# Kernel optimization log

Measured on AMD Instinct MI355X. Metric: run time of the kernel, lower is better.

## Reference

```python
"""Hybrid residual block for a chunk-causal streaming encoder (Hymba-style parallel head groups).

Each layer: h = RMSNorm(x); one combined input projection produces, for two parallel head groups,
  - multi-scale pooling mixer (PoolFormer style): value path (POOL_WIDTH) + SiLU gate path (POOL_WIDTH)
  - chunked attention with clipped relative-position bias (U2 / streaming Conformer style):
    q, k, v (ATTN_WIDTH each) + SiLU gate path (ATTN_WIDTH)
Branch outputs are gated, concatenated over head groups, passed through one output projection
and added to the residual stream. A final RMSNorm is applied after the stack.

Inputs:  x (BATCH, SEQ, D_MODEL) float32 plus per-layer parameters (leading DEPTH axis).
Output:  (BATCH, SEQ, D_MODEL).
"""
import math
import jax, jax.numpy as jnp
from jax import lax

D_MODEL = 1024
BATCH = 8
SEQ = 8192
DEPTH = 1

CHUNK = 64
MIX_WIDTH = D_MODEL
POOL_WIDTH = MIX_WIDTH // 2
ATTN_WIDTH = MIX_WIDTH - POOL_WIDTH
POOL_WINDOWS = (2, 4, 8, 16)
N_POOL_GROUPS = len(POOL_WINDOWS)
POOL_GROUP_DIM = POOL_WIDTH // N_POOL_GROUPS
HEAD_DIM = 64
N_HEADS = ATTN_WIDTH // HEAD_DIM
LEFT_CHUNKS = 8
BAND = (LEFT_CHUNKS + 1) * CHUNK
MAX_REL = 64
N_REL = 2 * MAX_REL + 1
IN_PROJ_WIDTH = 2 * POOL_WIDTH + 4 * ATTN_WIDTH
EPS = 1e-6
MASK_VALUE = -1e30


def rms_norm(x, g):
    xf = x.astype(jnp.float32)
    y = xf * lax.rsqrt(jnp.mean(xf * xf, axis=-1, keepdims=True) + EPS)
    return (y * g.astype(jnp.float32)).astype(x.dtype)


def multiscale_pool(v, pool_w, pool_scale):
    """Causal multi-scale pooling mixer. v: (B, S, POOL_WIDTH) -> (B, S, POOL_WIDTH)."""
    S = v.shape[1]
    vf = v.astype(jnp.float32)
    cs = jnp.pad(jnp.cumsum(vf, axis=1), ((0, 0), (1, 0), (0, 0)))
    t = jnp.arange(S)
    diffs = []
    for gi, w in enumerate(POOL_WINDOWS):
        sl = slice(gi * POOL_GROUP_DIM, (gi + 1) * POOL_GROUP_DIM)
        cs_g = cs[..., sl]
        lo = jnp.maximum(t + 1 - w, 0)
        win_sum = cs_g[:, 1:] - jnp.take(cs_g, lo, axis=1)
        count = (t + 1 - lo).astype(jnp.float32)[None, :, None]
        diffs.append(win_sum / count - vf[..., sl])
    d = jnp.stack(diffs, axis=2)
    y = jnp.einsum('bsgc,gcd->bsgd', d, pool_w.astype(jnp.float32))
    y = y.reshape(y.shape[0], S, POOL_WIDTH) * pool_scale.astype(jnp.float32)
    return y.astype(v.dtype)


def chunked_rel_attention(q, k, v, rel_bias):
    """Chunk-causal banded attention. q,k,v: (B, S, H, Dh); each chunk reads itself + LEFT_CHUNKS previous chunks."""
    B, S, H, Dh = q.shape
    n_chunks = S // CHUNK
    pad = LEFT_CHUNKS * CHUNK
    kp = jnp.pad(k, ((0, 0), (pad, 0), (0, 0), (0, 0)))
    vp = jnp.pad(v, ((0, 0), (pad, 0), (0, 0), (0, 0)))
    qc = jnp.moveaxis(q.reshape(B, n_chunks, CHUNK, H, Dh), 1, 0)
    i = jnp.arange(CHUNK)
    j = jnp.arange(BAND)
    rel = j[None, :] - pad - i[:, None]
    rel_idx = jnp.clip(rel, -MAX_REL, MAX_REL) + MAX_REL
    bias = rel_bias.astype(jnp.float32)[:, rel_idx]
    scale = 1.0 / math.sqrt(Dh)

    def one_chunk(args):
        c, qb = args
        start = c * CHUNK
        kb = lax.dynamic_slice_in_dim(kp, start, BAND, axis=1)
        vb = lax.dynamic_slice_in_dim(vp, start, BAND, axis=1)
        s = jnp.einsum('bqhd,bkhd->bhqk', qb, kb).astype(jnp.float32) * scale + bias[None]
        valid = (start + j - pad) >= 0
        s = jnp.where(valid[None, None, None, :], s, MASK_VALUE)
        p = jax.nn.softmax(s, axis=-1)
        return jnp.einsum('bhqk,bkhd->bqhd', p.astype(vb.dtype), vb)

    out = lax.map(one_chunk, (jnp.arange(n_chunks), qc))
    return jnp.moveaxis(out, 0, 1).reshape(B, S, H * Dh)


def setup_inputs(seed: int = 0) -> dict:
    key = jax.random.key(seed)
    ks = jax.random.split(key, 9)
    x = jax.random.normal(ks[0], (BATCH, SEQ, D_MODEL), jnp.float32)
    norm_gain = 1.0 + 0.02 * jax.random.normal(ks[1], (DEPTH, D_MODEL), jnp.float32)
    w_in = jax.random.normal(ks[2], (DEPTH, D_MODEL, IN_PROJ_WIDTH), jnp.float32) * D_MODEL ** -0.5
    pool_w = jax.random.normal(ks[3], (DEPTH, N_POOL_GROUPS, POOL_GROUP_DIM, POOL_GROUP_DIM), jnp.float32) * POOL_GROUP_DIM ** -0.5
    pool_scale = 1.0 + 0.02 * jax.random.normal(ks[4], (DEPTH, POOL_WIDTH), jnp.float32)
    rel_bias = 0.5 * jax.random.normal(ks[5], (DEPTH, N_HEADS, N_REL), jnp.float32)
    w_out = jax.random.normal(ks[6], (DEPTH, MIX_WIDTH, D_MODEL), jnp.float32) * MIX_WIDTH ** -0.5
    final_norm_gain = 1.0 + 0.02 * jax.random.normal(ks[7], (D_MODEL,), jnp.float32)
    return {"x": x, "norm_gain": norm_gain, "w_in": w_in, "pool_w": pool_w,
            "pool_scale": pool_scale, "rel_bias": rel_bias, "w_out": w_out,
            "final_norm_gain": final_norm_gain}


def reference(x, norm_gain, w_in, pool_w, pool_scale, rel_bias, w_out, final_norm_gain):
    B, S, _ = x.shape
    for layer in range(DEPTH):
        h = rms_norm(x, norm_gain[layer])
        proj = jnp.einsum('bsd,de->bse', h, w_in[layer])
        o = 0
        pool_v = proj[..., o:o + POOL_WIDTH]; o += POOL_WIDTH
        pool_g = proj[..., o:o + POOL_WIDTH]; o += POOL_WIDTH
        q = proj[..., o:o + ATTN_WIDTH]; o += ATTN_WIDTH
        k = proj[..., o:o + ATTN_WIDTH]; o += ATTN_WIDTH
        v = proj[..., o:o + ATTN_WIDTH]; o += ATTN_WIDTH
        attn_g = proj[..., o:o + ATTN_WIDTH]
        y_pool = multiscale_pool(pool_v, pool_w[layer], pool_scale[layer]) * jax.nn.silu(pool_g)
        qh = q.reshape(B, S, N_HEADS, HEAD_DIM)
        kh = k.reshape(B, S, N_HEADS, HEAD_DIM)
        vh = v.reshape(B, S, N_HEADS, HEAD_DIM)
        y_attn = chunked_rel_attention(qh, kh, vh, rel_bias[layer]) * jax.nn.silu(attn_g)
        y = jnp.concatenate([y_pool, y_attn], axis=-1)
        x = x + jnp.einsum('bse,ed->bsd', y, w_out[layer])
    return rms_norm(x, final_norm_gain)
```

## Files before the change

### kernel.hip

```cpp
#include <hip/hip_runtime.h>
#include <hip/hip_cooperative_groups.h>
#include <cstdio>
#include <cstdint>
__device__ __forceinline__ float xsum32(float v) { auto rr = __builtin_amdgcn_permlane32_swap(__builtin_bit_cast(unsigned, v), __builtin_bit_cast(unsigned, v), false, false); return __builtin_bit_cast(float, (unsigned)rr[0]) + __builtin_bit_cast(float, (unsigned)rr[1]); }
__device__ __forceinline__ float xmax32(float v) { auto rr = __builtin_amdgcn_permlane32_swap(__builtin_bit_cast(unsigned, v), __builtin_bit_cast(unsigned, v), false, false); return fmaxf(__builtin_bit_cast(float, (unsigned)rr[0]), __builtin_bit_cast(float, (unsigned)rr[1])); }
__device__ __forceinline__ float xsum16(float v) { auto rr = __builtin_amdgcn_permlane16_swap(__builtin_bit_cast(unsigned, v), __builtin_bit_cast(unsigned, v), false, false); return __builtin_bit_cast(float, (unsigned)rr[0]) + __builtin_bit_cast(float, (unsigned)rr[1]); }
namespace pg8 {
#define PG8_LAS __attribute__((address_space(3)))
typedef unsigned short bf16_t;
typedef short bf16x8 __attribute__((ext_vector_type(8)));
typedef float f32x4 __attribute__((ext_vector_type(4)));
typedef unsigned u32x4 __attribute__((ext_vector_type(4)));
constexpr int BM = 256, BK = 64, HALF = 128, HTB = HALF * BK * 2  , STAGE_BYTES = 8 * HTB, NXCD = 8, WGM = 8;

__host__ __device__ __forceinline__ int lds_byte(int r, int c) { const int st = (r >> 4) * 2 + (c >> 5), rr = r & 15, cc = c & 31, ob = rr * 64 + cc * 2; return st * 1024 + (ob ^ (((ob >> 9) & 1) << 5)); }
__host__ __device__ __forceinline__ void stage_rc(int b, int& R, int& C) { const int st = b / 1024, sb = b % 1024, swz = sb ^ (((sb >> 9) & 1) << 5); R = (st >> 1) * 16 + swz / 64; C = (st & 1) * 32 + (swz % 64) / 2; }
__host__ __device__ __forceinline__ int perm32(int rho) { const int n = rho >> 4, i = rho & 15; return 8 * (i >> 2) + 4 * n + (i & 3); }

struct Unit { int pm, pn; };
struct Gemm { const bf16_t* A; const bf16_t* Bt; int M, N, K; };

struct StaticOrder {
    int nM, nN, nwg, G, c;
    __host__ __device__ void init(int M, int N, int G_, int c_) { nM = M / BM; nN = N / BM; nwg = nM * nN; G = G_; c = c_; }
    __host__ __device__ bool next(int i, Unit& u) const {
        const long L = (long)i * G + c; if (L >= nwg) return false;
        int wgid = (int)L; { const int q = nwg / NXCD, r = nwg % NXCD, xcd = wgid % NXCD, off = wgid / NXCD; wgid = (xcd < r ? xcd * (q + 1) : r * (q + 1) + (xcd - r) * q) + off; }
        const int nig = WGM * nN, gid = wgid / nig, fm = gid * WGM, gsz = (nM - fm) < WGM ? (nM - fm) : WGM;
        u.pm = fm + ((wgid % nig) % gsz); u.pn = (wgid % nig) / gsz; return true;
    }
    __device__ __forceinline__ void a_ready(const Unit&) const {}
    __device__ __forceinline__ void done(const Unit&) const {}
};

__device__ __forceinline__ unsigned cvt_pk_bf16(float lo, float hi) { unsigned r; asm volatile("v_cvt_pk_bf16_f32 %0, %1, %2" : "=v"(r) : "v"(lo), "v"(hi)); return r; }
__device__ __forceinline__ unsigned short bf16_1(float v) { return (unsigned short)(cvt_pk_bf16(v, v) & 0xffffu); }
struct EpiProj {
    static constexpr bool PERM = true, AFTER_DRAIN = false;
    bf16_t* P; bf16_t* KF; bf16_t* VF;
    __device__ __forceinline__ void operator()(const f32x4 (&acc)[2][2][4][2], const Unit& u, int wr, int wc, int fr, int fq) const {
        const int row0 = u.pm * BM + wr * 64 + fr, col0 = u.pn * BM + wc * 32 + 8 * fq;
        if (u.pn == 6 || u.pn == 7) {
            const int b = row0 >> 13, s0 = row0 & 8191;
#pragma unroll
            for (int ai = 0; ai < 2; ++ai)
#pragma unroll
                for (int m = 0; m < 4; ++m) { const int s = s0 + ai * HALF + m * 16;
#pragma unroll
                    for (int bj = 0; bj < 2; ++bj) { const int ck = col0 - 1536 + bj * HALF, h = ck >> 6, d0 = ck & 63;
                        const size_t idx = ((((((size_t)(b * 8 + h) * 256 + (s >> 5)) * 4 + (d0 >> 4)) * 2 + ((d0 >> 3) & 1)) * 32 + (s & 31))) * 8;
                        const f32x4 v0 = acc[ai][bj][m][0], v1 = acc[ai][bj][m][1];
                        u32x4 w; w.x = cvt_pk_bf16(v0[0], v0[1]); w.y = cvt_pk_bf16(v0[2], v0[3]); w.z = cvt_pk_bf16(v1[0], v1[1]); w.w = cvt_pk_bf16(v1[2], v1[3]);
                        *(u32x4*)(KF + idx) = w; } }
        } else if (u.pn == 8 || u.pn == 9) {
            const int b = row0 >> 13, s0 = row0 & 8191;
#pragma unroll
            for (int ai = 0; ai < 2; ++ai)
#pragma unroll
                for (int m = 0; m < 4; ++m) { const int s = s0 + ai * HALF + m * 16;
                    const int sj = ((s >> 3) & 1) * 4 + (s & 3), shi = (s >> 2) & 1, ss2 = (s >> 4) & 1, sblk = s >> 5;
#pragma unroll
                    for (int bj = 0; bj < 2; ++bj) { const int cv = col0 - 2048 + bj * HALF, h = cv >> 6, d0 = cv & 63;
                        bf16_t* base = VF + (((((((size_t)(b * 8 + h) * 256 + sblk) * 2 + ss2) * 2 + (d0 >> 5)) * 2 + shi) * 32 + (d0 & 31))) * 8 + sj;
#pragma unroll
                        for (int n = 0; n < 2; ++n)
#pragma unroll
                            for (int e = 0; e < 4; ++e) base[(4 * n + e) * 8] = bf16_1(acc[ai][bj][m][n][e]); } }
        } else {
#pragma unroll
            for (int ai = 0; ai < 2; ++ai)
#pragma unroll
                for (int m = 0; m < 4; ++m) { bf16_t* rowp = P + (size_t)(row0 + ai * HALF + m * 16) * 3072 + col0;
#pragma unroll
                    for (int bj = 0; bj < 2; ++bj) { const f32x4 v0 = acc[ai][bj][m][0], v1 = acc[ai][bj][m][1];
                        u32x4 w; w.x = cvt_pk_bf16(v0[0], v0[1]); w.y = cvt_pk_bf16(v0[2], v0[3]); w.z = cvt_pk_bf16(v1[0], v1[1]); w.w = cvt_pk_bf16(v1[2], v1[3]);
                        *(u32x4*)(rowp + bj * HALF) = w; } }
        }
    }
};
struct EpiOut {
    static constexpr bool PERM = false, AFTER_DRAIN = false;
    const float* X; float* O; unsigned long long* rowacc; const float* gain;
    __device__ __forceinline__ void operator()(f32x4 (&acc)[2][2][4][2], const Unit& u, int wr, int wc, int fr, int fq) const {
        const int row0 = u.pm * BM + wr * 64 + fr, col0 = u.pn * BM + wc * 32 + 4 * fq;
#pragma unroll
        for (int ai = 0; ai < 2; ++ai)
#pragma unroll
            for (int m = 0; m < 4; ++m) { const int row = row0 + ai * HALF + m * 16; const size_t off = (size_t)row * 1024 + col0; float ss = 0.f;
#pragma unroll
                for (int bj = 0; bj < 2; ++bj)
#pragma unroll
                    for (int n = 0; n < 2; ++n) { const f32x4 xv = *(const f32x4*)(X + off + bj * HALF + n * 16); const f32x4 o = xv + acc[ai][bj][m][n];
                        acc[ai][bj][m][n] = o; ss += (o[0] * o[0] + o[1] * o[1]) + (o[2] * o[2] + o[3] * o[3]); }
                ss = xsum16(ss); ss = xsum32(ss);
                if (fq == 0) { const unsigned long long q = (unsigned long long)(ss * 1048576.0f + 0.5f);
                    (void)__hip_atomic_fetch_add(rowacc + row, (q << 8) | 1ull, __ATOMIC_RELAXED, __HIP_MEMORY_SCOPE_AGENT); } }
        f32x4 gv[2][2];
#pragma unroll
        for (int bj = 0; bj < 2; ++bj)
#pragma unroll
            for (int n = 0; n < 2; ++n) gv[bj][n] = *(const f32x4*)(gain + col0 + bj * HALF + n * 16);
        unsigned long long w[8];
        { unsigned sp = 0;
          for (;;) { bool ok = true;
#pragma unroll
              for (int t = 0; t < 8; ++t) { w[t] = __hip_atomic_load(rowacc + row0 + (t >> 2) * HALF + (t & 3) * 16, __ATOMIC_RELAXED, __HIP_MEMORY_SCOPE_AGENT); ok = ok && ((w[t] & 255ull) == 16ull); }
              if (__builtin_amdgcn_ballot_w64(!ok) == 0ull) break;
              __builtin_amdgcn_s_sleep(1); if (++sp > (1u << 20)) break; } }
#pragma unroll
        for (int ai = 0; ai < 2; ++ai)
#pragma unroll
            for (int m = 0; m < 4; ++m) { const int t = ai * 4 + m; const int row = row0 + ai * HALF + m * 16; const size_t off = (size_t)row * 1024 + col0;
                const float tot = (float)(w[t] >> 8) * (1.0f / 1048576.0f);
                const float rstd = 1.0f / sqrtf(tot * (1.f / 1024.f) + 1e-6f);
#pragma unroll
                for (int bj = 0; bj < 2; ++bj)
#pragma unroll
                    for (int n = 0; n < 2; ++n) __builtin_nontemporal_store(acc[ai][bj][m][n] * rstd * gv[bj][n], (f32x4*)(O + off + bj * HALF + n * 16)); }
    }
};
template <class Epi, class Sched, bool ALIGN_EPI = false, bool SP2 = false>
__device__ __forceinline__ void gemm_phase(PG8_LAS unsigned char* lds, const Gemm g, const Sched& S, const Epi& E, int wave_in) {
    int wv_ = wave_in; asm volatile("" : "+s"(wv_));
    int tid_ = (int)__builtin_amdgcn_mbcnt_hi(~0u, __builtin_amdgcn_mbcnt_lo(~0u, 0u)) + 64 * wv_; asm volatile("" : "+v"(tid_));
    const int tid = tid_, wid = __builtin_amdgcn_readfirstlane(tid >> 6), lane = tid & 63, wr = wid >> 2, wc = wid & 3, fr = lane & 15, fq = lane >> 4;
    const int K = g.K, nt = K / BK;
    unsigned voffA[2], voffB[2];
#pragma unroll
    for (int i = 0; i < 2; ++i) { int R, C; stage_rc(tid * 16 + i * 8192, R, C); const int Rb = Epi::PERM ? ((R & ~31) + perm32(R & 31)) : R;
        voffA[i] = (unsigned)(R * K + C) * 2u; voffB[i] = (unsigned)(Rb * K + C) * 2u; }
    const size_t kstep = (size_t)(BK * 2);
    const size_t hstep = (size_t)HALF * K * 2;
    const size_t tstep = 2 * hstep;
    const unsigned ldsw = (unsigned)wid * 1024u;
    const int aoff = lds_byte(wr * 64 + fr, fq * 8), boff = lds_byte(wc * 32 + fr, fq * 8);
#define PG8_SA(b, h) (((b) * 2 + (h)) * HTB)
#define PG8_SB(b, h) ((4 + (b) * 2 + (h)) * HTB)
#define PG8_STAGE(bufoff, gbase, voff) do { _Pragma("unroll") for (int _i = 0; _i < 2; ++_i) \
        __builtin_amdgcn_global_load_lds((const unsigned*)((const char*)(gbase) + (voff)[_i]), (PG8_LAS unsigned*)(lds + (bufoff) + ldsw + _i * 8192), 16, 0, 0); } while (0)
#define PG8_LDA(dst, b, h) do { _Pragma("unroll") for (int m = 0; m < 4; ++m) _Pragma("unroll") for (int k = 0; k < 2; ++k) dst[m][k] = *(const PG8_LAS bf16x8*)(lds + PG8_SA(b, h) + aoff + m * 2048 + k * 1024); } while (0)
#define PG8_LDB(dst, b, h) do { _Pragma("unroll") for (int n = 0; n < 2; ++n) _Pragma("unroll") for (int k = 0; k < 2; ++k) dst[n][k] = *(const PG8_LAS bf16x8*)(lds + PG8_SB(b, h) + boff + n * 2048 + k * 1024); } while (0)
#define PG8_MMA(ai, bj, At, Bt) do { __builtin_amdgcn_s_setprio(1); _Pragma("unroll") for (int m = 0; m < 4; ++m) _Pragma("unroll") for (int n = 0; n < 2; ++n) _Pragma("unroll") for (int k = 0; k < 2; ++k) \
        acc[ai][bj][m][n] = __builtin_amdgcn_mfma_f32_16x16x32_bf16(Bt[n][k], At[m][k], acc[ai][bj][m][n], 0, 0, 0); __builtin_amdgcn_s_setprio(0); } while (0)
#define PG8_WAIT_V(n) asm volatile("s_waitcnt vmcnt(" #n ")" ::: "memory")
#define PG8_WAIT_L(n) asm volatile("s_waitcnt lgkmcnt(" #n ")" ::: "memory")
#define PG8_BAR __builtin_amdgcn_s_barrier()
#define PG8_SCHED __builtin_amdgcn_sched_barrier(0)
    Unit cur, nxt; int ui = 0;
    if (!S.next(0, cur)) return;
    f32x4 acc[2][2][4][2];
#pragma unroll
    for (int a = 0; a < 2; ++a)
#pragma unroll
        for (int b = 0; b < 2; ++b)
#pragma unroll
            for (int m = 0; m < 4; ++m)
#pragma unroll
                for (int n = 0; n < 2; ++n) acc[a][b][m][n] = (f32x4){0.f, 0.f, 0.f, 0.f};
    bf16x8 At[4][2], B0[2][2], B1[2][2];
    const char* cA = (const char*)g.A + (size_t)cur.pm * tstep; const char* cB = (const char*)g.Bt + (size_t)cur.pn * tstep;
    S.a_ready(cur);
    if constexpr (SP2) {
        PG8_STAGE(PG8_SB(0, 0), cB, voffB); PG8_STAGE(PG8_SB(0, 1), cB + hstep, voffB); PG8_STAGE(PG8_SA(0, 0), cA, voffA); PG8_STAGE(PG8_SA(0, 1), cA + hstep, voffA);
        if (wr == 1) PG8_BAR;
        PG8_WAIT_V(2); PG8_BAR;
        PG8_STAGE(PG8_SB(1, 0), cB + kstep, voffB); PG8_STAGE(PG8_SA(1, 0), cA + kstep, voffA); PG8_STAGE(PG8_SB(1, 1), cB + hstep + kstep, voffB);
        PG8_WAIT_V(6); PG8_BAR;
    } else {
        PG8_STAGE(PG8_SB(0, 0), cB, voffB); PG8_STAGE(PG8_SA(0, 0), cA, voffA); PG8_STAGE(PG8_SB(0, 1), cB + hstep, voffB); PG8_STAGE(PG8_SA(0, 1), cA + hstep, voffA);
        if (wr == 1) PG8_BAR;
        PG8_WAIT_V(4); PG8_BAR;
        PG8_STAGE(PG8_SB(1, 0), cB + kstep, voffB); PG8_STAGE(PG8_SA(1, 0), cA + kstep, voffA); PG8_STAGE(PG8_SB(1, 1), cB + hstep + kstep, voffB);
        PG8_WAIT_V(6); PG8_BAR;
    }
    for (;;) {
        const bool has_next = S.next(ui + 1, nxt);
        const char* nA = has_next ? (const char*)g.A + (size_t)nxt.pm * tstep : cA; const char* nB = has_next ? (const char*)g.Bt + (size_t)nxt.pn * tstep : cB;
        for (int t = 0; t < nt; t += 2) {
            const bool last = (t == nt - 2);
            const char* a1 = cA + (size_t)(t + 1) * kstep;
            const char* a2 = last ? nA : cA + (size_t)(t + 2) * kstep; const char* b2 = last ? nB : cB + (size_t)(t + 2) * kstep;
            const char* a3 = a2 + kstep; const char* b3 = b2 + kstep;
            if (last && has_next) S.a_ready(nxt);
            if constexpr (SP2) {
            PG8_LDB(B0, 0, 0); PG8_LDB(B1, 0, 1); PG8_SCHED; PG8_LDA(At, 0, 0); PG8_STAGE(PG8_SA(1, 1), a1 + hstep, voffA);
            PG8_WAIT_V(8); PG8_WAIT_L(0); PG8_BAR; PG8_MMA(0, 0, At, B0); PG8_MMA(0, 1, At, B1); PG8_BAR; PG8_SCHED;
            PG8_LDA(At, 0, 1); PG8_STAGE(PG8_SB(0, 0), b2, voffB); PG8_STAGE(PG8_SB(0, 1), b2 + hstep, voffB); PG8_STAGE(PG8_SA(0, 0), a2, voffA);
            PG8_WAIT_V(8); PG8_WAIT_L(0); PG8_BAR; PG8_MMA(1, 0, At, B0); PG8_MMA(1, 1, At, B1); PG8_BAR; PG8_SCHED;
            PG8_LDB(B0, 1, 0); PG8_LDB(B1, 1, 1); PG8_SCHED; PG8_LDA(At, 1, 0); PG8_STAGE(PG8_SA(0, 1), a2 + hstep, voffA);
            PG8_WAIT_V(8); PG8_WAIT_L(0); PG8_BAR; PG8_MMA(0, 0, At, B0); PG8_MMA(0, 1, At, B1); PG8_BAR; PG8_SCHED;
            PG8_LDA(At, 1, 1); PG8_STAGE(PG8_SB(1, 0), b3, voffB); PG8_STAGE(PG8_SB(1, 1), b3 + hstep, voffB); PG8_STAGE(PG8_SA(1, 0), a3, voffA);
            PG8_WAIT_V(8); PG8_WAIT_L(0); PG8_BAR; PG8_MMA(1, 0, At, B0); PG8_MMA(1, 1, At, B1); PG8_BAR; PG8_SCHED;
            } else {
            PG8_LDB(B0, 0, 0); PG8_SCHED; PG8_LDA(At, 0, 0); PG8_STAGE(PG8_SA(1, 1), a1 + hstep, voffA);
            PG8_WAIT_L(8); PG8_BAR; PG8_WAIT_L(0); PG8_MMA(0, 0, At, B0); PG8_BAR; PG8_SCHED;
            PG8_LDB(B1, 0, 1); PG8_STAGE(PG8_SB(0, 0), b2, voffB);
            PG8_BAR; PG8_WAIT_L(0); PG8_MMA(0, 1, At, B1); PG8_BAR;
            PG8_LDA(At, 0, 1); PG8_STAGE(PG8_SA(0, 0), a2, voffA);
            PG8_BAR; PG8_WAIT_L(0); PG8_MMA(1, 0, At, B0); PG8_BAR; PG8_SCHED;
            PG8_STAGE(PG8_SB(0, 1), b2 + hstep, voffB);
            PG8_WAIT_V(6); PG8_BAR; PG8_MMA(1, 1, At, B1); PG8_BAR;
            PG8_LDB(B0, 1, 0); PG8_SCHED; PG8_LDA(At, 1, 0); PG8_STAGE(PG8_SA(0, 1), a2 + hstep, voffA);
            PG8_WAIT_L(8); PG8_BAR; PG8_WAIT_L(0); PG8_MMA(0, 0, At, B0); PG8_BAR; PG8_SCHED;
            PG8_LDB(B1, 1, 1); PG8_STAGE(PG8_SB(1, 0), b3, voffB);
            PG8_BAR; PG8_WAIT_L(0); PG8_MMA(0, 1, At, B1); PG8_BAR;
            PG8_LDA(At, 1, 1); PG8_STAGE(PG8_SA(1, 0), a3, voffA);
            PG8_BAR; PG8_WAIT_L(0); PG8_MMA(1, 0, At, B0); PG8_BAR; PG8_SCHED;
// ... 69 lines not shown
template <bool POOLF> __device__ __forceinline__ void p0_transpose_item(const float* W, int K, int N, bf16* WT, LAS float* scr, int item, int lane) {
    const int nblk = N / 32, kb = item / nblk, nb = item % nblk, k0 = 64 * kb, n0 = 32 * nb;
#pragma unroll 8
    for (int i = 0; i < 32; ++i) { const int kk = 2 * i + (lane >> 5); scr[kk * 33 + (lane & 31)] = W[(size_t)(k0 + kk) * N + n0 + (lane & 31)]; }
    asm volatile("s_waitcnt lgkmcnt(0)" ::: "memory");
    const int c = lane & 7;
#pragma unroll
    for (int j = 0; j < 4; ++j) { const int n = (lane >> 3) + 8 * j; const LAS float* s = scr + (8 * c) * 33 + n;
        u32x4 o; o.x = pk2(s[0 * 33], s[1 * 33]); o.y = pk2(s[2 * 33], s[3 * 33]); o.z = pk2(s[4 * 33], s[5 * 33]); o.w = pk2(s[6 * 33], s[7 * 33]);
        if (POOLF) { const int k = k0 + 8 * c, nn = n0 + n; *(u32x4*)(WT + (size_t)(((((k >> 4) * 4 + (nn >> 5)) * 2 + ((k >> 3) & 1)) * 32 + (nn & 31)) * 8)) = o; }
        else *(u32x4*)(WT + (size_t)(n0 + n) * K + k0 + 8 * c) = o; }
    asm volatile("s_waitcnt lgkmcnt(0)" ::: "memory");
}

typedef unsigned v4u __attribute__((ext_vector_type(4)));
#define XB_TMO      128
#define XB_XCNT(j)  (256  + 64 * (j))
#define XB_XSUB(j)  (1280 + 64 * (j))
#define XB_XGEN(j)  (2304 + 64 * (j))
#define XB_TOP      3328
#define XB_TOPGEN   3392
#define XCD_BAR_WORDS 3456
#define XB_SPIN_CAP (1u << 18)

__device__ __forceinline__ unsigned xb_ld(unsigned* p)              { return __hip_atomic_load(p, __ATOMIC_RELAXED, __HIP_MEMORY_SCOPE_AGENT); }
__device__ __forceinline__ unsigned xb_add(unsigned* p, unsigned v) { return __hip_atomic_fetch_add(p, v, __ATOMIC_RELAXED, __HIP_MEMORY_SCOPE_AGENT); }
__device__ __forceinline__ unsigned xb_xcc_id() { return (unsigned)__builtin_amdgcn_s_getreg((3 << 11) | 20) & 0xFu; }
#define XB_SPIN(cond, bar) do { unsigned _sp = 0; while (cond) { __builtin_amdgcn_s_sleep(1); \
    if ((++_sp & 255u) == 0u) { if (xb_ld(&(bar)[XB_TMO])) break; if (_sp > XB_SPIN_CAP) { atomicAdd(&(bar)[XB_TMO], 1u); break; } } } } while (0)

struct XcdBarrier {
    unsigned* bar; unsigned x;
    volatile LAS unsigned* st;
};

__device__ __forceinline__ XcdBarrier xcd_barrier_post(unsigned* bar, volatile LAS unsigned* st) {
    XcdBarrier b; b.bar = bar; b.x = xb_xcc_id(); b.st = st;
    if (threadIdx.x == 0) (void)xb_add(&bar[XB_XCNT(b.x)], 1u);
    return b;
}
__device__ __forceinline__ void xcd_barrier_complete(unsigned* bar, unsigned x, unsigned& nloc, unsigned& nx) {
    const unsigned G = gridDim.x * gridDim.y * gridDim.z;
    unsigned sum, cnt, mine, sp = 0u;
    for (;;) {
        sum = 0u; cnt = 0u; mine = 0u;
#pragma unroll
        for (unsigned j = 0; j < 16; ++j) { const unsigned c = xb_ld(&bar[XB_XCNT(j)]); sum += c; cnt += (c > 0u) ? 1u : 0u; mine = (j == x) ? c : mine; }
        if (sum == G) break;
        __builtin_amdgcn_s_sleep(1);
        if ((++sp & 255u) == 0u) { if (xb_ld(&bar[XB_TMO])) break; if (sp > XB_SPIN_CAP) { atomicAdd(&bar[XB_TMO], 1u); break; } }
    }
    nloc = mine > 0u ? mine : 1u; nx = cnt > 0u ? cnt : 1u;
}

__device__ __forceinline__ void xcd_barrier(const XcdBarrier& b) {
    asm volatile("s_waitcnt vmcnt(0)" ::: "memory");
    __syncthreads();
    if (threadIdx.x == 0) {
        unsigned* bar = b.bar;
        __builtin_amdgcn_s_waitcnt(0);
        unsigned nloc = b.st[0], nx = b.st[1];
        if (nloc == 0u) { xcd_barrier_complete(bar, b.x, nloc, nx); b.st[0] = nloc; b.st[1] = nx; }
        const unsigned old = xb_add(&bar[XB_XSUB(b.x)], 1u);
        const unsigned gen = old / nloc;
        if (old + 1u == (gen + 1u) * nloc) {
            __builtin_amdgcn_fence(__ATOMIC_RELEASE, "agent");
            asm volatile("s_waitcnt vmcnt(0)" ::: "memory");
            const unsigned og = xb_add(&bar[XB_TOP], 1u);
            const unsigned tg = og / nx;
            if (og + 1u == (tg + 1u) * nx) xb_add(&bar[XB_TOPGEN], 1u);
            else XB_SPIN(xb_ld(&bar[XB_TOPGEN]) == tg, bar);
            __builtin_amdgcn_fence(__ATOMIC_ACQUIRE, "agent");
            xb_add(&bar[XB_XGEN(b.x)], 1u);
            asm volatile("s_waitcnt vmcnt(0)" ::: "memory");
        } else {
            XB_SPIN(xb_ld(&bar[XB_XGEN(b.x)]) == gen, bar);
            __builtin_amdgcn_fence(__ATOMIC_ACQUIRE, "agent");
            asm volatile("s_waitcnt vmcnt(0)" ::: "memory");
        }
    }
    __syncthreads();
}

__device__ __forceinline__ int lane_id() { int l = (int)__builtin_amdgcn_mbcnt_hi(~0u, __builtin_amdgcn_mbcnt_lo(~0u, 0u)); asm volatile("" : "+v"(l)); return l; }
struct Args { const float* x; const float* norm_gain; const float* w_in; const float* pool_w; const float* pool_scale; const float* rel_bias; const float* w_out; const float* fgain; float* out; unsigned char* ws; };

constexpr int PROW = 272;
constexpr int WREG = 12800;
struct Gates { u32x2 g[8]; };
__device__ __forceinline__ void gate_load(Gates& G, const bf16* gbase, int lane) {
    const unsigned goff = (unsigned)((lane >> 4) * NPROJ + 4 * (lane & 15));
#pragma unroll
    for (int it = 0; it < 8; ++it) G.g[it] = *(const u32x2*)(gbase + (goff + (unsigned)(4 * it * NPROJ)));
}
template <bool SCALE> __device__ __forceinline__ void epi_tile(LAS unsigned char* wl, const f32x16& v0, const f32x16& v1, float mul, const Gates& G, bf16* ybase, const float* scale, int lane) {
    LAS unsigned char* wp = wl + (lane & 31) * PROW + (lane >> 5) * 16;
#pragma unroll
    for (int i4 = 0; i4 < 4; ++i4) {
        *(LAS f32x4*)(wp + i4 * 32) = (f32x4){v0[4 * i4] * mul, v0[4 * i4 + 1] * mul, v0[4 * i4 + 2] * mul, v0[4 * i4 + 3] * mul};
        *(LAS f32x4*)(wp + 128 + i4 * 32) = (f32x4){v1[4 * i4] * mul, v1[4 * i4 + 1] * mul, v1[4 * i4 + 2] * mul, v1[4 * i4 + 3] * mul};
    }
    const int rr = lane >> 4, piece = lane & 15;
    const unsigned yoff = (unsigned)(rr * DM + 4 * piece);
    f32x4 s = (f32x4){1.f, 1.f, 1.f, 1.f};
    if (SCALE) s = *(const f32x4*)(scale + 4 * piece);
#pragma unroll
    for (int it = 0; it < 8; ++it) { const int row = 4 * it + rr;
        const f32x4 x = *(const LAS f32x4*)(wl + row * PROW + piece * 16);
        const u32x2 gw = G.g[it];
        const float o0 = x[0] * s[0] * silu_f(bf_lo(gw.x)), o1 = x[1] * s[1] * silu_f(bf_hi(gw.x)), o2 = x[2] * s[2] * silu_f(bf_lo(gw.y)), o3 = x[3] * s[3] * silu_f(bf_hi(gw.y));
        u32x2 ow; ow.x = pkbf(o0, o1); ow.y = pkbf(o2, o3); *(u32x2*)(ybase + (yoff + (unsigned)(4 * it * DM))) = ow; }
}
template <int W> __device__ __forceinline__ bf16x8 pool_window(const LAS unsigned char* rp, float inv) {
    float sum[8], own[8];
#pragma unroll
    for (int e = 0; e < 8; ++e) { sum[e] = 0.f; own[e] = 0.f; }
#pragma unroll
    for (int i = 0; i < W; ++i) {
        const u32x4 w = *(const LAS u32x4*)(rp - i * PROW);
        const float f[8] = {bf_lo(w.x), bf_hi(w.x), bf_lo(w.y), bf_hi(w.y), bf_lo(w.z), bf_hi(w.z), bf_lo(w.w), bf_hi(w.w)};
#pragma unroll
        for (int e = 0; e < 8; ++e) { sum[e] += f[e]; if (i == 0) own[e] = f[e]; }
        if ((i & 3) == 3) __builtin_amdgcn_sched_barrier(0);
    }
    u32x4 o; o.x = pkbf(sum[0] * inv - own[0], sum[1] * inv - own[1]); o.y = pkbf(sum[2] * inv - own[2], sum[3] * inv - own[3]);
    o.z = pkbf(sum[4] * inv - own[4], sum[5] * inv - own[5]); o.w = pkbf(sum[6] * inv - own[6], sum[7] * inv - own[7]);
    return __builtin_bit_cast(bf16x8, o);
}
template <int W> __device__ __forceinline__ void pool_unit(const bf16* proj, const bf16* pwf, const float* pool_scale, bf16* Y, LAS unsigned char* wl, int b, int c, int g, int th, int lane) {
    const int r32 = lane & 31, hi = lane >> 5;
    const int sb = c * CHUNK + th * 32, s = sb + r32;
    const char* wt = (const char*)(pwf + (size_t)g * 128 * 128); const unsigned l16 = (unsigned)lane * 16u;
    bf16x8 wfx[8], wfy[8];
#pragma unroll
    for (int t = 0; t < 8; ++t) wfx[t] = *(const bf16x8*)(wt + t * 1024 + l16);
#pragma unroll
    for (int t = 0; t < 8; ++t) wfy[t] = *(const bf16x8*)(wt + (8 + t) * 1024 + l16);
#pragma unroll
    for (int i = 0; i < 12; ++i) { const int r0 = 4 * i + (lane >> 4), r = r0 < 46 ? r0 : 46, piece = lane & 15, u = sb - 15 + r, uc = u > 0 ? u : 0;
        u32x4 w = *(const u32x4*)(proj + ((size_t)b * SEQ + uc) * NPROJ + g * 128 + piece * 8);
        if (u < 0) w = (u32x4){0u, 0u, 0u, 0u};
        *(LAS u32x4*)(wl + r * PROW + piece * 16) = w; }
    const int cnt = (s + 1 < W) ? (s + 1) : W; const float inv = 1.f / (float)cnt;
    const LAS unsigned char* rp0 = wl + (r32 + 15) * PROW + hi * 16;
    f32x16 acc[4];
#pragma unroll
    for (int db = 0; db < 4; ++db)
#pragma unroll
        for (int i = 0; i < 16; ++i) acc[db][i] = 0.f;
    const size_t row0 = (size_t)b * SEQ + sb;
    Gates g0, g1;
#pragma unroll
    for (int kp = 0; kp < 4; ++kp) {
#pragma unroll
        for (int k2 = 0; k2 < 2; ++k2) { const int ks = 2 * kp + k2;
            const bf16x8 df = pool_window<W>(rp0 + ks * 32, inv);
#pragma unroll
            for (int db = 0; db < 4; ++db) acc[db] = __builtin_amdgcn_mfma_f32_32x32x16_bf16((kp & 1) ? wfy[k2 * 4 + db] : wfx[k2 * 4 + db], df, acc[db], 0, 0, 0);
            __builtin_amdgcn_sched_barrier(0); }
        if (kp == 0) {
#pragma unroll
            for (int t = 0; t < 8; ++t) wfx[t] = *(const bf16x8*)(wt + (16 + t) * 1024 + l16);
        }
        if (kp == 1) {
#pragma unroll
            for (int t = 0; t < 8; ++t) wfy[t] = *(const bf16x8*)(wt + (24 + t) * 1024 + l16);
        }
        if (kp == 2) gate_load(g0, proj + row0 * NPROJ + (512 + g * 128), lane);
        __builtin_amdgcn_sched_barrier(0);
    }
    gate_load(g1, proj + row0 * NPROJ + (512 + g * 128 + 64), lane);
    epi_tile<true>(wl, acc[0], acc[1], 1.f, g0, Y + row0 * DM + g * 128, pool_scale + g * 128, lane);
    epi_tile<true>(wl, acc[2], acc[3], 1.f, g1, Y + row0 * DM + (g * 128 + 64), pool_scale + (g * 128 + 64), lane);
}
__device__ __forceinline__ void attn_unit(const bf16* proj, const bf16* KF, const bf16* VF, bf16* Y, const LAS float* tab, LAS unsigned char* wl, int b, int c, int h, int lane) {
    const int r32 = lane & 31, hi = lane >> 5;
    const int jstart = (c < 8) ? (8 - c) : 0;
    const char* kbase = (const char*)(KF + (size_t)(b * 8 + h) * 256 * 2048);
    const char* vbase = (const char*)(VF + (size_t)(b * 8 + h) * 256 * 2048);
    const unsigned l16 = (unsigned)lane * 16u;
#pragma unroll
    for (int qh = 0; qh < 2; ++qh) { const size_t rowq = (size_t)b * SEQ + c * CHUNK + qh * 32 + r32;
#pragma unroll
        for (int ds = 0; ds < 4; ++ds) { const bf16x8 q = *(const bf16x8*)(proj + rowq * NPROJ + 1024 + h * 64 + 16 * ds + 8 * hi); *(LAS bf16x8*)(wl + (qh * 4 + ds) * 1024 + l16) = q; } }
    bf16x8 kf[8];
    { const int kblk = (c - 8 + jstart) * 2;
#pragma unroll
        for (int t = 0; t < 8; ++t) kf[t] = *(const bf16x8*)(kbase + (size_t)kblk * 4096 + t * 1024 + l16); }
    float m[2] = {-1e30f, -1e30f}, l[2] = {0.f, 0.f}; f32x16 o[2][2];
#pragma unroll
    for (int qh = 0; qh < 2; ++qh)
#pragma unroll
        for (int db = 0; db < 2; ++db)
#pragma unroll
            for (int i = 0; i < 16; ++i) o[qh][db][i] = 0.f;
    for (int j = jstart; j <= 8; ++j) {
        const int kblk = (c - 8 + j) * 2;
        __builtin_amdgcn_sched_barrier(0);
        bf16x8 vf[8];
#pragma unroll
        for (int t = 0; t < 8; ++t) vf[t] = *(const bf16x8*)(vbase + (size_t)kblk * 4096 + t * 1024 + l16);
        __builtin_amdgcn_sched_barrier(0);
#pragma unroll
        for (int qh = 0; qh < 2; ++qh) {
            const int dq = 4 * hi - (qh * 32 + r32);
            f32x16 sc[2];
            { bf16x8 qf[4];
#pragma unroll
              for (int ds = 0; ds < 4; ++ds) qf[ds] = *(const LAS bf16x8*)(wl + (qh * 4 + ds) * 1024 + l16);
#pragma unroll
              for (int kb = 0; kb < 2; ++kb) {
#pragma unroll
                for (int i = 0; i < 16; ++i) sc[kb][i] = 0.f;
#pragma unroll
                for (int ds = 0; ds < 4; ++ds) sc[kb] = __builtin_amdgcn_mfma_f32_32x32x16_bf16(kf[kb * 4 + ds], qf[ds], sc[kb], 0, 0, 0);
              } }
            if (qh == 1) {
                __builtin_amdgcn_sched_barrier(0);
                if (j < 8) {
#pragma unroll
                    for (int t = 0; t < 8; ++t) kf[t] = *(const bf16x8*)(kbase + (size_t)(kblk + 2) * 4096 + t * 1024 + l16);
                }
                __builtin_amdgcn_sched_barrier(0);
            }
            const bool cb_tile = (j <= 6);
            if (!cb_tile) {
                const LAS float* tp = tab + ((j == 8) ? 64 : (129 + 63)) + dq;
#pragma unroll
                for (int kb = 0; kb < 2; ++kb)
#pragma unroll
                    for (int i = 0; i < 16; ++i) sc[kb][i] = sc[kb][i] * SCL + tp[32 * kb + (i & 3) + 8 * (i >> 2)];
            }
            float mt = sc[0][0];
#pragma unroll
            for (int kb = 0; kb < 2; ++kb)
#pragma unroll
                for (int i = 0; i < 16; ++i) mt = fmaxf(mt, sc[kb][i]);
            mt = xmax32(mt);
            const float b0 = tab[0];
            const float mts = cb_tile ? (mt * SCL + b0) : mt;
            if (__builtin_amdgcn_ballot_w64(mts > m[qh] + 8.0f) != 0ull) {
                const float mn = fmaxf(m[qh], mts); const float alpha = __builtin_amdgcn_exp2f(m[qh] - mn); m[qh] = mn; l[qh] *= alpha;
#pragma unroll
                for (int db = 0; db < 2; ++db)
#pragma unroll
                    for (int i = 0; i < 16; ++i) o[qh][db][i] *= alpha;
            }
            float ls = 0.f;
            if (cb_tile) { const float cb = b0 - m[qh];
#pragma unroll
                for (int kb = 0; kb < 2; ++kb)
#pragma unroll
                    for (int i = 0; i < 16; ++i) { const float p = __builtin_amdgcn_exp2f(sc[kb][i] * SCL + cb); sc[kb][i] = p; ls += p; }
            } else { const float mr = m[qh];
#pragma unroll
                for (int kb = 0; kb < 2; ++kb)
#pragma unroll
                    for (int i = 0; i < 16; ++i) { const float p = __builtin_amdgcn_exp2f(sc[kb][i] - mr); sc[kb][i] = p; ls += p; }
            }
            l[qh] += ls;
#pragma unroll
            for (int kb = 0; kb < 2; ++kb)
#pragma unroll
                for (int s2 = 0; s2 < 2; ++s2) {
                    u32x4 pw; pw.x = pkbf(sc[kb][8 * s2 + 0], sc[kb][8 * s2 + 1]); pw.y = pkbf(sc[kb][8 * s2 + 2], sc[kb][8 * s2 + 3]);
                    pw.z = pkbf(sc[kb][8 * s2 + 4], sc[kb][8 * s2 + 5]); pw.w = pkbf(sc[kb][8 * s2 + 6], sc[kb][8 * s2 + 7]);
                    const bf16x8 pf = __builtin_bit_cast(bf16x8, pw);
#pragma unroll
                    for (int db = 0; db < 2; ++db) o[qh][db] = __builtin_amdgcn_mfma_f32_32x32x16_bf16(vf[(kb * 2 + s2) * 2 + db], pf, o[qh][db], 0, 0, 0);
                }
        }
    }
    { const size_t row0 = (size_t)b * SEQ + c * CHUNK;
      Gates g0, g1;
      gate_load(g0, proj + row0 * NPROJ + (2560 + h * 64), lane);
      gate_load(g1, proj + (row0 + 32) * NPROJ + (2560 + h * 64), lane);
      const float inv0 = 1.f / xsum32(l[0]), inv1 = 1.f / xsum32(l[1]);
      epi_tile<false>(wl, o[0][0], o[0][1], inv0, g0, Y + row0 * DM + (512 + h * 64), nullptr, lane);
      epi_tile<false>(wl, o[1][0], o[1][1], inv1, g1, Y + (row0 + 32) * DM + (512 + h * 64), nullptr, lane); }
}

__global__ void __launch_bounds__(NWAVES * 64, 2) fwd_mega(Args a) {
    extern __shared__ __attribute__((aligned(16))) unsigned char lds[];
    cg::grid_group grid = cg::this_grid();
    const int wave = __builtin_amdgcn_readfirstlane((int)threadIdx.x >> 6);
    const int G = gridDim.x, bx = blockIdx.x; const int vcu = (G % 8 == 0) ? (bx % 8) * (G / 8) + bx / 8 : bx;
    unsigned char* ws = a.ws;
    bf16* WinT = (bf16*)(ws + WS_WINT); bf16* WoutT = (bf16*)(ws + WS_WOUTT); bf16* PoolWT = (bf16*)(ws + WS_POOLWT);
    float* part = (float*)(ws + WS_PART); bf16* XN = (bf16*)(ws + WS_XN); bf16* PROJ = (bf16*)(ws + WS_PROJ); bf16* VF = (bf16*)(ws + WS_VT); bf16* KF = (bf16*)(ws + WS_KF); bf16* Y = (bf16*)(ws + WS_Y);
    const int gw = vcu * NWAVES + wave, NGW = G * NWAVES;
    volatile LAS unsigned* xst = (volatile LAS unsigned*)((LAS unsigned char*)lds + 131072);
    if (threadIdx.x < 2) xst[threadIdx.x] = 0u;
    __syncthreads();
    const XcdBarrier xbar = xcd_barrier_post((unsigned*)ws, xst);

    {
        const int lane = lane_id();
        LAS float* scr = (LAS float*)((LAS unsigned char*)lds + wave * 16384);
        constexpr int I_IN = (DM / 64) * (NPROJ / 32), I_OUT = (DM / 64) * (DM / 32), I_PW = (128 / 64) * (128 / 32);
        constexpr int NITEMS = I_IN + I_OUT + 4 * I_PW;
        for (int it = gw; it < NITEMS; it += NGW) {
            int r = it;
            if (r < I_IN) { p0_transpose_item<false>(a.w_in, DM, NPROJ, WinT, scr, r, lane); continue; } r -= I_IN;
            if (r < I_OUT) { p0_transpose_item<false>(a.w_out, DM, DM, WoutT, scr, r, lane); continue; } r -= I_OUT;
            const int g = r / I_PW; r -= g * I_PW;
            p0_transpose_item<true>(a.pool_w + (size_t)g * 128 * 128, 128, 128, PoolWT + (size_t)g * 128 * 128, scr, r, lane);
        }
        f32x4 gv[4];
#pragma unroll
        for (int j = 0; j < 4; ++j) gv[j] = ((const f32x4*)a.norm_gain)[lane + 64 * j];
        for (int m0 = gw * 8; m0 < M; m0 += NGW * 8) {
            f32x4 v[8][4];
#pragma unroll
            for (int r = 0; r < 8; ++r) { const f32x4* xr = (const f32x4*)(a.x + (size_t)(m0 + r) * DM) + lane;
#pragma unroll
                for (int j = 0; j < 4; ++j) v[r][j] = __builtin_nontemporal_load(xr + 64 * j); }
#pragma unroll
            for (int r = 0; r < 8; ++r) { float ss = 0.f;
#pragma unroll
                for (int j = 0; j < 4; ++j) ss += (v[r][j][0] * v[r][j][0] + v[r][j][1] * v[r][j][1]) + (v[r][j][2] * v[r][j][2] + v[r][j][3] * v[r][j][3]);
                const float rstd = 1.0f / sqrtf(wave_sum(ss) * (1.f / DM) + EPS);
                unsigned long long* o8 = (unsigned long long*)(XN + (size_t)(m0 + r) * DM) + lane;
#pragma unroll
                for (int j = 0; j < 4; ++j) { const f32x4 t = v[r][j] * rstd * gv[j]; o8[64 * j] = (unsigned long long)pkbf(t[0], t[1]) | ((unsigned long long)pkbf(t[2], t[3]) << 32); } }
        }
    }
    if (a.ws == nullptr) grid.sync();
    xcd_barrier(xbar);

    {
        pg8::Gemm g{XN, WinT, M, NPROJ, DM}; pg8::StaticOrder S; S.init(M, NPROJ, G, bx);
        pg8::EpiProj E{PROJ, KF, VF};
        pg8::gemm_phase<pg8::EpiProj, pg8::StaticOrder, PG8_ALIGN, PG8_SP2>((PG8_LAS unsigned char*)lds, g, S, E, wave);
    }
    xcd_barrier(xbar);

    {
        LAS float* tab = (LAS float*)((LAS unsigned char*)lds + NWAVES * WREG);
        LAS unsigned char* wl = (LAS unsigned char*)lds + wave * WREG;
        const int lane = lane_id(), tid = wave * 64 + lane;
        for (int i = tid; i < 8 * 256; i += NWAVES * 64) { const int hh = i >> 8, e = i & 255;
            const int src_i = (e < 129) ? e : ((e - 129 - 63) > 0 ? (e - 129 - 63) : 0); tab[i] = a.rel_bias[hh * 129 + src_i] * LOG2E; }
        __syncthreads();
        for (int unit = vcu; unit < BATCH * NCHUNK; unit += G) {
            const int b = unit / NCHUNK, c = unit % NCHUNK;
            const int g = ((wave >> 1) + (unit / G)) & 3, th = wave & 1;
            int ln = lane; asm volatile("" : "+v"(ln));
            switch (g) {
                case 0: pool_unit<2>(PROJ, PoolWT, a.pool_scale, Y, wl, b, c, 0, th, ln); break;
                case 1: pool_unit<4>(PROJ, PoolWT, a.pool_scale, Y, wl, b, c, 1, th, ln); break;
                case 2: pool_unit<8>(PROJ, PoolWT, a.pool_scale, Y, wl, b, c, 2, th, ln); break;
                default: pool_unit<16>(PROJ, PoolWT, a.pool_scale, Y, wl, b, c, 3, th, ln); break;
            }
            asm volatile("" : "+v"(ln));
            attn_unit(PROJ, KF, VF, Y, tab + wave * 256, wl, b, c, wave, ln);
        }
    }
    xcd_barrier(xbar);

    {
        pg8::Gemm g{Y, WoutT, M, DM, DM}; pg8::StaticOrder S; S.init(M, DM, G, bx);
        pg8::EpiOut E{a.x, a.out, (unsigned long long*)(ws + 131072), a.fgain};
        pg8::gemm_phase<pg8::EpiOut, pg8::StaticOrder, PG8_ALIGN, PG8_SP2>((PG8_LAS unsigned char*)lds, g, S, E, wave);
    }
}

extern "C" void kernel_launch(void* const* d_in, const int* in_sizes, int n_in, void* d_out, int out_size, void* d_ws, size_t ws_size, hipStream_t stream) {
    static int grid = 0;
    if (grid == 0) {
        if (n_in != 8 || in_sizes[0] != M * DM || out_size != M * DM || ws_size < WS_END) { fprintf(stderr, "kernel_launch: unexpected shapes (n_in %d, in0 %d, out %d, ws %zu); nothing launched\n", n_in, n_in > 0 ? in_sizes[0] : -1, out_size, ws_size); grid = -1; return; }
        int dev = 0, cus = 0, per_cu = 0;
        if (hipGetDevice(&dev) != hipSuccess || hipDeviceGetAttribute(&cus, hipDeviceAttributeMultiprocessorCount, dev) != hipSuccess) { fprintf(stderr, "kernel_launch: device query failed\n"); grid = -1; return; }
        if (hipFuncSetAttribute((const void*)fwd_mega, hipFuncAttributeMaxDynamicSharedMemorySize, LDS_BYTES) != hipSuccess) { fprintf(stderr, "kernel_launch: hipFuncSetAttribute failed\n"); grid = -1; return; }
        if (hipOccupancyMaxActiveBlocksPerMultiprocessor(&per_cu, (const void*)fwd_mega, NWAVES * 64, LDS_BYTES) != hipSuccess || per_cu < 1) { fprintf(stderr, "kernel_launch: occupancy query gave %d blocks per CU\n", per_cu); (void)hipGetLastError(); grid = -1; return; }
        grid = cus * per_cu;
    }
    if (grid < 0) return;
    if (hipMemsetAsync(d_ws, 0, 131072 + 524288, stream) != hipSuccess) { fprintf(stderr, "kernel_launch: hipMemsetAsync failed\n"); return; }
    Args a{};
    a.x = (const float*)d_in[0]; a.norm_gain = (const float*)d_in[1]; a.w_in = (const float*)d_in[2]; a.pool_w = (const float*)d_in[3]; a.pool_scale = (const float*)d_in[4];
    a.rel_bias = (const float*)d_in[5]; a.w_out = (const float*)d_in[6]; a.fgain = (const float*)d_in[7]; a.out = (float*)d_out; a.ws = (unsigned char*)d_ws;
    void* args[] = {&a};
    hipError_t e = hipLaunchCooperativeKernel((const void*)fwd_mega, dim3(grid), dim3(NWAVES * 64), args, LDS_BYTES, stream);
    if (e != hipSuccess) fprintf(stderr, "kernel_launch: cooperative launch failed: %s (grid %d)\n", hipGetErrorString(e), grid);
}
```

Baseline: 885.2 us.

## Prefetch attention Q and gates during pool phase, tweak epilogue cache hints

```diff
diff --git a/kernel.hip b/kernel.hip
--- a/kernel.hip
+++ b/kernel.hip
@@ -5,6 +5,7 @@
 __device__ __forceinline__ float xsum32(float v) { auto rr = __builtin_amdgcn_permlane32_swap(__builtin_bit_cast(unsigned, v), __builtin_bit_cast(unsigned, v), false, false); return __builtin_bit_cast(float, (unsigned)rr[0]) + __builtin_bit_cast(float, (unsigned)rr[1]); }
 __device__ __forceinline__ float xmax32(float v) { auto rr = __builtin_amdgcn_permlane32_swap(__builtin_bit_cast(unsigned, v), __builtin_bit_cast(unsigned, v), false, false); return fmaxf(__builtin_bit_cast(float, (unsigned)rr[0]), __builtin_bit_cast(float, (unsigned)rr[1])); }
 __device__ __forceinline__ float xsum16(float v) { auto rr = __builtin_amdgcn_permlane16_swap(__builtin_bit_cast(unsigned, v), __builtin_bit_cast(unsigned, v), false, false); return __builtin_bit_cast(float, (unsigned)rr[0]) + __builtin_bit_cast(float, (unsigned)rr[1]); }
+__device__ __forceinline__ unsigned lane_now() { unsigned z = 0u; asm volatile("" : "+s"(z)); return __builtin_amdgcn_mbcnt_hi(~0u, __builtin_amdgcn_mbcnt_lo(~0u, z)); }
 namespace pg8 {
 #define PG8_LAS __attribute__((address_space(3)))
 typedef unsigned short bf16_t;
@@ -90,7 +91,7 @@
 #pragma unroll
                 for (int bj = 0; bj < 2; ++bj)
 #pragma unroll
-                    for (int n = 0; n < 2; ++n) { const f32x4 xv = *(const f32x4*)(X + off + bj * HALF + n * 16); const f32x4 o = xv + acc[ai][bj][m][n];
+                    for (int n = 0; n < 2; ++n) { const f32x4 xv = __builtin_nontemporal_load((const f32x4*)(X + off + bj * HALF + n * 16)); const f32x4 o = xv + acc[ai][bj][m][n];
                         acc[ai][bj][m][n] = o; ss += (o[0] * o[0] + o[1] * o[1]) + (o[2] * o[2] + o[3] * o[3]); }
                 ss = xsum16(ss); ss = xsum32(ss);
                 if (fq == 0) { const unsigned long long q = (unsigned long long)(ss * 1048576.0f + 0.5f);
@@ -116,13 +117,13 @@
 #pragma unroll
                 for (int bj = 0; bj < 2; ++bj)
 #pragma unroll
-                    for (int n = 0; n < 2; ++n) __builtin_nontemporal_store(acc[ai][bj][m][n] * rstd * gv[bj][n], (f32x4*)(O + off + bj * HALF + n * 16)); }
+                    for (int n = 0; n < 2; ++n) *(f32x4*)(O + off + bj * HALF + n * 16) = acc[ai][bj][m][n] * rstd * gv[bj][n]; }
     }
 };
 template <class Epi, class Sched, bool ALIGN_EPI = false, bool SP2 = false>
 __device__ __forceinline__ void gemm_phase(PG8_LAS unsigned char* lds, const Gemm g, const Sched& S, const Epi& E, int wave_in) {
     int wv_ = wave_in; asm volatile("" : "+s"(wv_));
-    int tid_ = (int)__builtin_amdgcn_mbcnt_hi(~0u, __builtin_amdgcn_mbcnt_lo(~0u, 0u)) + 64 * wv_; asm volatile("" : "+v"(tid_));
+    int tid_ = (int)lane_now() + 64 * wv_; asm volatile("" : "+v"(tid_));
     const int tid = tid_, wid = __builtin_amdgcn_readfirstlane(tid >> 6), lane = tid & 63, wr = wid >> 2, wc = wid & 3, fr = lane & 15, fq = lane >> 4;
     const int K = g.K, nt = K / BK;
     unsigned voffA[2], voffB[2];
@@ -358,14 +359,16 @@
     __syncthreads();
 }
 
-__device__ __forceinline__ int lane_id() { int l = (int)__builtin_amdgcn_mbcnt_hi(~0u, __builtin_amdgcn_mbcnt_lo(~0u, 0u)); asm volatile("" : "+v"(l)); return l; }
+__device__ __forceinline__ int lane_id() { int l = (int)lane_now(); asm volatile("" : "+v"(l)); return l; }
 struct Args { const float* x; const float* norm_gain; const float* w_in; const float* pool_w; const float* pool_scale; const float* rel_bias; const float* w_out; const float* fgain; float* out; unsigned char* ws; };
 
 constexpr int PROW = 272;
 constexpr int WREG = 12800;
+__device__ __forceinline__ float max3f(float a, float b, float c) { float r; asm("v_max3_f32 %0, %1, %2, %3" : "=v"(r) : "v"(a), "v"(b), "v"(c)); return r; }
 struct Gates { u32x2 g[8]; };
 __device__ __forceinline__ void gate_load(Gates& G, const bf16* gbase, int lane) {
-    const unsigned goff = (unsigned)((lane >> 4) * NPROJ + 4 * (lane & 15));
+    int lo_ = lane; asm volatile("" : "+v"(lo_));
+    const unsigned goff = (unsigned)((lo_ >> 4) * NPROJ + 4 * (lo_ & 15));
 #pragma unroll
     for (int it = 0; it < 8; ++it) G.g[it] = *(const u32x2*)(gbase + (goff + (unsigned)(4 * it * NPROJ)));
 }
@@ -376,7 +379,8 @@
         *(LAS f32x4*)(wp + i4 * 32) = (f32x4){v0[4 * i4] * mul, v0[4 * i4 + 1] * mul, v0[4 * i4 + 2] * mul, v0[4 * i4 + 3] * mul};
         *(LAS f32x4*)(wp + 128 + i4 * 32) = (f32x4){v1[4 * i4] * mul, v1[4 * i4 + 1] * mul, v1[4 * i4 + 2] * mul, v1[4 * i4 + 3] * mul};
     }
-    const int rr = lane >> 4, piece = lane & 15;
+    int lo_ = lane; asm volatile("" : "+v"(lo_));
+    const int rr = lo_ >> 4, piece = lo_ & 15;
     const unsigned yoff = (unsigned)(rr * DM + 4 * piece);
     f32x4 s = (f32x4){1.f, 1.f, 1.f, 1.f};
     if (SCALE) s = *(const f32x4*)(scale + 4 * piece);
@@ -403,7 +407,7 @@
     o.z = pkbf(sum[4] * inv - own[4], sum[5] * inv - own[5]); o.w = pkbf(sum[6] * inv - own[6], sum[7] * inv - own[7]);
     return __builtin_bit_cast(bf16x8, o);
 }
-template <int W> __device__ __forceinline__ void pool_unit(const bf16* proj, const bf16* pwf, const float* pool_scale, bf16* Y, LAS unsigned char* wl, int b, int c, int g, int th, int lane) {
+template <int W> __device__ __forceinline__ void pool_unit(const bf16* proj, const bf16* pwf, const float* pool_scale, bf16* Y, LAS unsigned char* wl, int b, int c, int g, int th, int lane, bf16x8 (&qpre)[8], int h) {
     const int r32 = lane & 31, hi = lane >> 5;
     const int sb = c * CHUNK + th * 32, s = sb + r32;
     const char* wt = (const char*)(pwf + (size_t)g * 128 * 128); const unsigned l16 = (unsigned)lane * 16u;
@@ -442,23 +446,25 @@
 #pragma unroll
             for (int t = 0; t < 8; ++t) wfy[t] = *(const bf16x8*)(wt + (24 + t) * 1024 + l16);
         }
-        if (kp == 2) gate_load(g0, proj + row0 * NPROJ + (512 + g * 128), lane);
+        if (kp == 2) { gate_load(g0, proj + row0 * NPROJ + (512 + g * 128), lane);
+            int lq = lane; asm volatile("" : "+v"(lq));
+            const bf16* qp = proj + ((size_t)b * SEQ + c * CHUNK + (lq & 31)) * NPROJ + (1024 + h * 64 + 8 * (lq >> 5));
+#pragma unroll
+            for (int t = 0; t < 8; ++t) qpre[t] = *(const bf16x8*)(qp + (unsigned)((t >> 2) * 32 * NPROJ + 16 * (t & 3))); }
         __builtin_amdgcn_sched_barrier(0);
     }
     gate_load(g1, proj + row0 * NPROJ + (512 + g * 128 + 64), lane);
     epi_tile<true>(wl, acc[0], acc[1], 1.f, g0, Y + row0 * DM + g * 128, pool_scale + g * 128, lane);
     epi_tile<true>(wl, acc[2], acc[3], 1.f, g1, Y + row0 * DM + (g * 128 + 64), pool_scale + (g * 128 + 64), lane);
 }
-__device__ __forceinline__ void attn_unit(const bf16* proj, const bf16* KF, const bf16* VF, bf16* Y, const LAS float* tab, LAS unsigned char* wl, int b, int c, int h, int lane) {
+__device__ __forceinline__ void attn_unit(const bf16* proj, const bf16* KF, const bf16* VF, bf16* Y, const LAS float* tab, LAS unsigned char* wl, int b, int c, int h, int lane, const bf16x8 (&qpre)[8]) {
     const int r32 = lane & 31, hi = lane >> 5;
     const int jstart = (c < 8) ? (8 - c) : 0;
     const char* kbase = (const char*)(KF + (size_t)(b * 8 + h) * 256 * 2048);
     const char* vbase = (const char*)(VF + (size_t)(b * 8 + h) * 256 * 2048);
     const unsigned l16 = (unsigned)lane * 16u;
 #pragma unroll
-    for (int qh = 0; qh < 2; ++qh) { const size_t rowq = (size_t)b * SEQ + c * CHUNK + qh * 32 + r32;
-#pragma unroll
-        for (int ds = 0; ds < 4; ++ds) { const bf16x8 q = *(const bf16x8*)(proj + rowq * NPROJ + 1024 + h * 64 + 16 * ds + 8 * hi); *(LAS bf16x8*)(wl + (qh * 4 + ds) * 1024 + l16) = q; } }
+    for (int t = 0; t < 8; ++t) *(LAS bf16x8*)(wl + t * 1024 + l16) = qpre[t];
     bf16x8 kf[8];
     { const int kblk = (c - 8 + jstart) * 2;
 #pragma unroll
@@ -490,12 +496,20 @@
                 for (int i = 0; i < 16; ++i) sc[kb][i] = 0.f;
 #pragma unroll
                 for (int ds = 0; ds < 4; ++ds) sc[kb] = __builtin_amdgcn_mfma_f32_32x32x16_bf16(kf[kb * 4 + ds], qf[ds], sc[kb], 0, 0, 0);
-              } }
+              }
+              asm volatile("s_nop 15\n\ts_nop 7" : "+v"(sc[0]), "+v"(sc[1])); }
             if (qh == 1) {
                 __builtin_amdgcn_sched_barrier(0);
                 if (j < 8) {
 #pragma unroll
                     for (int t = 0; t < 8; ++t) kf[t] = *(const bf16x8*)(kbase + (size_t)(kblk + 2) * 4096 + t * 1024 + l16);
+                } else {
+                    int lo_ = lane; asm volatile("" : "+v"(lo_));
+                    const bf16* gb = proj + ((size_t)b * SEQ + c * CHUNK) * NPROJ + (2560 + h * 64) + (unsigned)((lo_ >> 4) * NPROJ + 4 * (lo_ & 15));
+#pragma unroll
+                    for (int t = 0; t < 8; ++t) {
+                        const u32x2 ga = *(const u32x2*)(gb + (unsigned)((8 * t) * NPROJ)), gc = *(const u32x2*)(gb + (unsigned)((8 * t + 4) * NPROJ));
+                        u32x4 w; w.x = ga.x; w.y = ga.y; w.z = gc.x; w.w = gc.y; kf[t] = __builtin_bit_cast(bf16x8, w); }
                 }
                 __builtin_amdgcn_sched_barrier(0);
             }
@@ -507,11 +521,11 @@
 #pragma unroll
                     for (int i = 0; i < 16; ++i) sc[kb][i] = sc[kb][i] * SCL + tp[32 * kb + (i & 3) + 8 * (i >> 2)];
             }
-            float mt = sc[0][0];
-#pragma unroll
-            for (int kb = 0; kb < 2; ++kb)
-#pragma unroll
-                for (int i = 0; i < 16; ++i) mt = fmaxf(mt, sc[kb][i]);
+            float mt;
+            { float ma = max3f(sc[0][0], sc[0][1], sc[0][2]), mb = max3f(sc[1][0], sc[1][1], sc[1][2]);
+#pragma unroll
+              for (int i = 3; i < 15; i += 2) { ma = max3f(ma, sc[0][i], sc[0][i + 1]); mb = max3f(mb, sc[1][i], sc[1][i + 1]); }
+              mt = max3f(ma, mb, sc[0][15]); mt = max3f(mt, sc[1][15], sc[1][15]); }
             mt = xmax32(mt);
             const float b0 = tab[0];
             const float mts = cb_tile ? (mt * SCL + b0) : mt;
@@ -549,8 +563,9 @@
     }
     { const size_t row0 = (size_t)b * SEQ + c * CHUNK;
       Gates g0, g1;
-      gate_load(g0, proj + row0 * NPROJ + (2560 + h * 64), lane);
-      gate_load(g1, proj + (row0 + 32) * NPROJ + (2560 + h * 64), lane);
+#pragma unroll
+      for (int t = 0; t < 4; ++t) { const u32x4 w0 = __builtin_bit_cast(u32x4, kf[t]), w1 = __builtin_bit_cast(u32x4, kf[4 + t]);
+          g0.g[2 * t] = (u32x2){w0.x, w0.y}; g0.g[2 * t + 1] = (u32x2){w0.z, w0.w}; g1.g[2 * t] = (u32x2){w1.x, w1.y}; g1.g[2 * t + 1] = (u32x2){w1.z, w1.w}; }
       const float inv0 = 1.f / xsum32(l[0]), inv1 = 1.f / xsum32(l[1]);
       epi_tile<false>(wl, o[0][0], o[0][1], inv0, g0, Y + row0 * DM + (512 + h * 64), nullptr, lane);
       epi_tile<false>(wl, o[1][0], o[1][1], inv1, g1, Y + (row0 + 32) * DM + (512 + h * 64), nullptr, lane); }
@@ -622,14 +637,15 @@
             const int b = unit / NCHUNK, c = unit % NCHUNK;
             const int g = ((wave >> 1) + (unit / G)) & 3, th = wave & 1;
             int ln = lane; asm volatile("" : "+v"(ln));
+            bf16x8 qpre[8];
             switch (g) {
-                case 0: pool_unit<2>(PROJ, PoolWT, a.pool_scale, Y, wl, b, c, 0, th, ln); break;
-                case 1: pool_unit<4>(PROJ, PoolWT, a.pool_scale, Y, wl, b, c, 1, th, ln); break;
-                case 2: pool_unit<8>(PROJ, PoolWT, a.pool_scale, Y, wl, b, c, 2, th, ln); break;
-                default: pool_unit<16>(PROJ, PoolWT, a.pool_scale, Y, wl, b, c, 3, th, ln); break;
+                case 0: pool_unit<2>(PROJ, PoolWT, a.pool_scale, Y, wl, b, c, 0, th, ln, qpre, wave); break;
+                case 1: pool_unit<4>(PROJ, PoolWT, a.pool_scale, Y, wl, b, c, 1, th, ln, qpre, wave); break;
+                case 2: pool_unit<8>(PROJ, PoolWT, a.pool_scale, Y, wl, b, c, 2, th, ln, qpre, wave); break;
+                default: pool_unit<16>(PROJ, PoolWT, a.pool_scale, Y, wl, b, c, 3, th, ln, qpre, wave); break;
             }
             asm volatile("" : "+v"(ln));
-            attn_unit(PROJ, KF, VF, Y, tab + wave * 256, wl, b, c, wave, ln);
+            attn_unit(PROJ, KF, VF, Y, tab + wave * 256, wl, b, c, wave, ln, qpre);
         }
     }
     xcd_barrier(xbar);
```

New measurement: 861.1 us. -2.7%, faster.
